# Kernel optimization log

Measured on AMD Instinct MI355X. Metric: run time of the kernel, lower is better.

Reference implementation:

```python
import math
import jax
import jax.numpy as jnp
from jax import lax

D_MODEL = 1024
BATCH = 16
SEQ = 2048
DEPTH = 2

CHUNK = 64
Q_BLOCK = 128
D_FF = 4 * D_MODEL
NORM_EPS = 1e-6

FOX_HEADS = 8
FOX_HEAD_DIM = D_MODEL // 16
FOX_W = FOX_HEADS * FOX_HEAD_DIM
FOX_F_BIAS_MEAN = 2.0
GDN_HEADS = 4
GDN_HEAD_DIM = D_MODEL // 8
GDN_W = GDN_HEADS * GDN_HEAD_DIM
GDN_CONV = 4
EVEN_SPLIT = (FOX_W, FOX_W, FOX_W, FOX_HEADS,
              GDN_W, GDN_W, GDN_W, GDN_HEADS, GDN_HEADS, GDN_W)
EVEN_IN = 3 * FOX_W + FOX_HEADS + 4 * GDN_W + 2 * GDN_HEADS

HGRN_EXPAND = 128
HGRN_HEADS = D_MODEL // HGRN_EXPAND
HGRN_HEAD_DIM = HGRN_EXPAND
ODD_IN = 4 * D_MODEL


def rms_norm(x, gain):
    xf = x.astype(jnp.float32)
    y = xf * lax.rsqrt(jnp.mean(xf * xf, axis=-1, keepdims=True) + NORM_EPS)
    return (y * gain.astype(jnp.float32)).astype(x.dtype)


def l2_normalize(x):
    xf = x.astype(jnp.float32)
    return xf * lax.rsqrt(jnp.sum(xf * xf, axis=-1, keepdims=True) + NORM_EPS)


def split_cols(z, sizes):
    out, start = [], 0
    for s in sizes:
        out.append(z[..., start:start + s])
        start += s
    return out


def causal_depthwise_conv(x, w):
    k_w, c = w.shape
    return lax.conv_general_dilated(
        x, w[:, None, :].astype(x.dtype), window_strides=(1,),
        padding=[(k_w - 1, 0)], dimension_numbers=("NWC", "WIO", "NWC"),
        feature_group_count=c)


def squared_relu_mlp(h, w1, w2):
    a = jax.nn.relu(h @ w1)
    return (a * a) @ w2


def forgetting_attention(q, k, v, f_logit):
    b, t, h, dh = q.shape
    c = jnp.cumsum(jax.nn.log_sigmoid(f_logit.astype(jnp.float32)), axis=1)
    c = c.transpose(0, 2, 1)
    scale = dh ** -0.5
    outs = []
    for i in range(t // Q_BLOCK):
        q0, q1 = i * Q_BLOCK, (i + 1) * Q_BLOCK
        s = jnp.einsum("bqhd,bkhd->bhqk", q[:, q0:q1], k[:, :q1]).astype(jnp.float32) * scale
        s = s + c[:, :, q0:q1, None] - c[:, :, None, :q1]
        mask = (q0 + jnp.arange(Q_BLOCK))[:, None] >= jnp.arange(q1)[None, :]
        s = jnp.where(mask, s, -jnp.inf)
        p = jax.nn.softmax(s, axis=-1).astype(v.dtype)
        outs.append(jnp.einsum("bhqk,bkhd->bqhd", p, v[:, :q1]))
    return jnp.concatenate(outs, axis=1)


def gated_delta_rule(q, k, v, log_alpha, beta):
    b, h, t, dk = q.shape
    dv = v.shape[-1]
    n = t // CHUNK
    rs = lambda a: a.reshape(b, h, n, CHUNK, *a.shape[3:])
    q = rs(q * dk ** -0.5)
    k, v = rs(k), rs(v)
    beta = rs(beta)
    g = jnp.cumsum(rs(log_alpha), axis=-1)
    idx = jnp.arange(CHUNK)
    causal = idx[:, None] >= idx[None, :]
    strict = idx[:, None] > idx[None, :]
    decay = jnp.exp(jnp.where(causal, g[..., :, None] - g[..., None, :], -jnp.inf))
    k_beta = k * beta[..., None]
    a_mat = jnp.where(strict, jnp.einsum("bhnck,bhndk->bhncd", k_beta, k) * decay, 0.0)
    eye = jnp.eye(CHUNK, dtype=jnp.float32)
    rhs = jnp.concatenate([v * beta[..., None], k_beta * jnp.exp(g)[..., None]], axis=-1)
    wu = lax.linalg.triangular_solve(eye + a_mat, rhs, left_side=True, lower=True,
                                     unit_diagonal=True)
    u, w = wu[..., :dv], wu[..., dv:]
    qk = jnp.where(causal, jnp.einsum("bhnck,bhndk->bhncd", q, k) * decay, 0.0)
    q_dec = q * jnp.exp(g)[..., None]
    g_last = g[..., -1]
    k_dec = k * jnp.exp(g_last[..., None] - g)[..., None]

    def step(s_state, xs):
        qk_i, q_dec_i, k_dec_i, u_i, w_i, gl_i = xs
        v_new = u_i - jnp.einsum("bhck,bhkv->bhcv", w_i, s_state)
        o = (jnp.einsum("bhck,bhkv->bhcv", q_dec_i, s_state)
             + jnp.einsum("bhcd,bhdv->bhcv", qk_i, v_new))
        s_state = (s_state * jnp.exp(gl_i)[..., None, None]
                   + jnp.einsum("bhck,bhcv->bhkv", k_dec_i, v_new))
        return s_state, o

    xs = tuple(jnp.moveaxis(a, 2, 0) for a in (qk, q_dec, k_dec, u, w, g_last))
    s0 = jnp.zeros((b, h, dk, dv), jnp.float32)
    _, o = lax.scan(step, s0, xs)
    return jnp.moveaxis(o, 0, 2).reshape(b, h, t, dv)


def hgrn2_recurrence(q, k, i_val, log_f):
    b, h, t, dk = q.shape
    dv = i_val.shape[-1]
    n = t // CHUNK
    rs = lambda a: a.reshape(b, h, n, CHUNK, a.shape[-1])
    q, k, i_val = rs(q), rs(k), rs(i_val)
    bcum = jnp.cumsum(rs(log_f), axis=-2)
    b_last = bcum[..., -1, :]
    q_dec = q * jnp.exp(bcum)
    k_dec = k * jnp.exp(b_last[..., None, :] - bcum)
    idx = jnp.arange(CHUNK)
    causal = (idx[:, None] >= idx[None, :])[:, :, None]

    def step(s_state, xs):
        q_i, k_i, v_i, b_i, q_dec_i, k_dec_i, bl_i = xs
        diff = b_i[:, :, :, None, :] - b_i[:, :, None, :, :]
        dec = jnp.exp(jnp.where(causal, diff, -jnp.inf))
        a_mat = jnp.einsum("bhtk,bhsk,bhtsk->bhts", q_i, k_i, dec)
        o = (jnp.einsum("bhtk,bhkv->bhtv", q_dec_i, s_state)
             + jnp.einsum("bhts,bhsv->bhtv", a_mat, v_i))
        s_state = (s_state * jnp.exp(bl_i)[..., None]
                   + jnp.einsum("bhsk,bhsv->bhkv", k_dec_i, v_i))
        return s_state, o

    xs = tuple(jnp.moveaxis(a, 2, 0) for a in (q, k, i_val, bcum, q_dec, k_dec, b_last))
    s0 = jnp.zeros((b, h, dk, dv), jnp.float32)
    _, o = lax.scan(step, s0, xs)
    return jnp.moveaxis(o, 0, 2).reshape(b, h, t, dv)


def fox_gdn_mixer(h, w_in, fox_q_norm, fox_k_norm, fox_f_bias, gdn_conv, gdn_A_log,
                  gdn_dt_bias, gdn_o_norm, w_out):
    b, t, _ = h.shape
    z = h @ w_in
    fq, fk, fv, ff, gq, gk, gv, gb, ga, gg = split_cols(z, EVEN_SPLIT)
    fq = rms_norm(fq.reshape(b, t, FOX_HEADS, FOX_HEAD_DIM), fox_q_norm)
    fk = rms_norm(fk.reshape(b, t, FOX_HEADS, FOX_HEAD_DIM), fox_k_norm)
    fv = fv.reshape(b, t, FOX_HEADS, FOX_HEAD_DIM)
    fox_o = forgetting_attention(fq, fk, fv, ff + fox_f_bias)
    fox_o = fox_o.reshape(b, t, FOX_W).astype(h.dtype)
    conv = jax.nn.silu(causal_depthwise_conv(jnp.concatenate([gq, gk, gv], axis=-1), gdn_conv))
    cq, ck, cv = split_cols(conv, (GDN_W, GDN_W, GDN_W))
    to_heads = lambda a: a.reshape(b, t, GDN_HEADS, GDN_HEAD_DIM).transpose(0, 2, 1, 3)
    q = to_heads(l2_normalize(cq.reshape(b, t, GDN_HEADS, GDN_HEAD_DIM)).reshape(b, t, GDN_W))
    k = to_heads(l2_normalize(ck.reshape(b, t, GDN_HEADS, GDN_HEAD_DIM)).reshape(b, t, GDN_W))
    v = to_heads(cv.astype(jnp.float32))
    beta = jax.nn.sigmoid(gb.astype(jnp.float32)).transpose(0, 2, 1)
    log_alpha = (-jnp.exp(gdn_A_log.astype(jnp.float32))
                 * jax.nn.softplus(ga.astype(jnp.float32) + gdn_dt_bias.astype(jnp.float32)))
    gdn_o = gated_delta_rule(q, k, v, log_alpha.transpose(0, 2, 1), beta)
    gdn_o = gdn_o.transpose(0, 2, 1, 3)
    gate = jax.nn.silu(gg.astype(jnp.float32)).reshape(b, t, GDN_HEADS, GDN_HEAD_DIM)
    gdn_o = (rms_norm(gdn_o, gdn_o_norm) * gate).reshape(b, t, GDN_W).astype(h.dtype)
    return jnp.concatenate([fox_o, gdn_o], axis=-1) @ w_out


def hgrn2_mixer(h, w_in, lower_bound, o_norm, w_out):
    b, t, _ = h.shape
    z = h @ w_in
    zq, zf, zi, zg = split_cols(z, (D_MODEL, D_MODEL, D_MODEL, D_MODEL))
    q = jax.nn.silu(zq.astype(jnp.float32))
    f = lower_bound + (1.0 - lower_bound) * jax.nn.sigmoid(zf.astype(jnp.float32))
    k = 1.0 - f
    log_f = jnp.log(f)
    to_heads = lambda a: a.reshape(b, t, HGRN_HEADS, HGRN_HEAD_DIM).transpose(0, 2, 1, 3)
    o = hgrn2_recurrence(to_heads(q), to_heads(k), to_heads(zi.astype(jnp.float32)),
                         to_heads(log_f))
    o = o.transpose(0, 2, 1, 3)
    gate = jax.nn.silu(zg.astype(jnp.float32)).reshape(b, t, HGRN_HEADS, HGRN_HEAD_DIM)
    o = (rms_norm(o, o_norm) * gate).reshape(b, t, D_MODEL).astype(h.dtype)
    return o @ w_out


def setup_inputs(seed: int = 0) -> dict:
    key = jax.random.key(seed)
    ks = jax.random.split(key, 24)
    f32 = jnp.float32

    def dense(k, fan_in, fan_out):
        return jax.random.normal(k, (fan_in, fan_out), f32) * fan_in ** -0.5

    def gain(k, n):
        return 1.0 + 0.1 * jax.random.normal(k, (n,), f32)

    dt = jnp.exp(jax.random.uniform(ks[8], (GDN_HEADS,), f32, math.log(1e-3), math.log(1e-1)))
    return {
        "x": jax.random.normal(ks[0], (BATCH, SEQ, D_MODEL), f32),
        "l0_mix_norm": gain(ks[1], D_MODEL),
        "l0_w_in": dense(ks[2], D_MODEL, EVEN_IN),
        "l0_fox_q_norm": gain(ks[3], FOX_HEAD_DIM),
        "l0_fox_k_norm": gain(ks[4], FOX_HEAD_DIM),
        "l0_fox_f_bias": FOX_F_BIAS_MEAN + 0.1 * jax.random.normal(ks[5], (FOX_HEADS,), f32),
        "l0_gdn_conv": jax.random.normal(ks[6], (GDN_CONV, 3 * GDN_W), f32) * GDN_CONV ** -0.5,
        "l0_gdn_A_log": jnp.log(jax.random.uniform(ks[7], (GDN_HEADS,), f32, 1.0, 16.0)),
        "l0_gdn_dt_bias": dt + jnp.log(-jnp.expm1(-dt)),
        "l0_gdn_o_norm": gain(ks[9], GDN_HEAD_DIM),
        "l0_w_out": dense(ks[10], FOX_W + GDN_W, D_MODEL),
        "l0_ffn_norm": gain(ks[11], D_MODEL),
        "l0_w_ff1": dense(ks[12], D_MODEL, D_FF),
        "l0_w_ff2": dense(ks[13], D_FF, D_MODEL),
        "l1_mix_norm": gain(ks[14], D_MODEL),
        "l1_w_in": dense(ks[15], D_MODEL, ODD_IN),
        "l1_hgrn_o_norm": gain(ks[16], HGRN_HEAD_DIM),
        "l1_w_out": dense(ks[17], D_MODEL, D_MODEL),
        "l1_ffn_norm": gain(ks[18], D_MODEL),
        "l1_w_ff1": dense(ks[19], D_MODEL, D_FF),
        "l1_w_ff2": dense(ks[20], D_FF, D_MODEL),
        "hgrn_lb_logits": 0.5 * jax.random.normal(ks[21], (DEPTH, D_MODEL), f32),
    }


def reference(x, l0_mix_norm, l0_w_in, l0_fox_q_norm, l0_fox_k_norm, l0_fox_f_bias,
              l0_gdn_conv, l0_gdn_A_log, l0_gdn_dt_bias, l0_gdn_o_norm, l0_w_out,
              l0_ffn_norm, l0_w_ff1, l0_w_ff2, l1_mix_norm, l1_w_in, l1_hgrn_o_norm,
              l1_w_out, l1_ffn_norm, l1_w_ff1, l1_w_ff2, hgrn_lb_logits):
    lb_soft = jax.nn.softmax(hgrn_lb_logits.astype(jnp.float32), axis=0)
    lower_bounds = jnp.cumsum(lb_soft, axis=0) - lb_soft[0]
    layers = (
        dict(mix_norm=l0_mix_norm, ffn_norm=l0_ffn_norm, w_ff1=l0_w_ff1, w_ff2=l0_w_ff2),
        dict(mix_norm=l1_mix_norm, ffn_norm=l1_ffn_norm, w_ff1=l1_w_ff1, w_ff2=l1_w_ff2),
    )
    for l in range(DEPTH):
        p = layers[l]
        h = rms_norm(x, p["mix_norm"])
        if l % 2 == 0:
            mix = fox_gdn_mixer(h, l0_w_in, l0_fox_q_norm, l0_fox_k_norm, l0_fox_f_bias,
                                l0_gdn_conv, l0_gdn_A_log, l0_gdn_dt_bias, l0_gdn_o_norm,
                                l0_w_out)
        else:
            mix = hgrn2_mixer(h, l1_w_in, lower_bounds[l], l1_hgrn_o_norm, l1_w_out)
        x = x + mix.astype(x.dtype)
        x = x + squared_relu_mlp(rms_norm(x, p["ffn_norm"]), p["w_ff1"], p["w_ff2"]).astype(x.dtype)
    return x
```

## Files before the change

### kernel.hip

```cpp
#include <hip/hip_runtime.h>
#include <hip/hip_cooperative_groups.h>
#include <cstdio>
#include <cstdint>
namespace cg = cooperative_groups;
__device__ __forceinline__ int lane_id_() { int l; asm volatile("v_mbcnt_lo_u32_b32 %0, -1, 0\n\tv_mbcnt_hi_u32_b32 %0, -1, %0" : "=v"(l)); return l; }
#define TIDX(wv_) ((wv_) * 64 + lane_id_())
namespace pg8 {
#define PG8_LAS __attribute__((address_space(3)))
typedef unsigned short bf16_t;
typedef short bf16x8 __attribute__((ext_vector_type(8)));
typedef float f32x4 __attribute__((ext_vector_type(4)));
typedef unsigned u32x4 __attribute__((ext_vector_type(4)));
constexpr int BM = 256, BK = 64, HALF = 128, HTB = HALF * BK * 2  , STAGE_BYTES = 8 * HTB, NXCD = 8, WGM = 8;

__host__ __device__ __forceinline__ int lds_byte(int r, int c) { const int st = (r >> 4) * 2 + (c >> 5), rr = r & 15, cc = c & 31, ob = rr * 64 + cc * 2; return st * 1024 + (ob ^ (((ob >> 9) & 1) << 5)); }
__host__ __device__ __forceinline__ void stage_rc(int b, int& R, int& C) { const int st = b / 1024, sb = b % 1024, swz = sb ^ (((sb >> 9) & 1) << 5); R = (st >> 1) * 16 + swz / 64; C = (st & 1) * 32 + (swz % 64) / 2; }
__host__ __device__ __forceinline__ int perm32(int rho) { const int n = rho >> 4, i = rho & 15; return 8 * (i >> 2) + 4 * n + (i & 3); }

struct Unit { int pm, pn; };
struct Gemm { const bf16_t* A; const bf16_t* Bt; int M, N, K; };

struct StaticOrder {
    int nM, nN, nwg, G, c, wgm;
    __host__ __device__ void init(int M, int N, int G_, int c_, int wgm_ = WGM) { nM = M / BM; nN = N / BM; nwg = nM * nN; G = G_; c = c_; wgm = wgm_; }
// ... 52 lines not shown
        if (wr == 1) PG8_BAR;
        PG8_WAIT_V(2); PG8_BAR;
        PG8_STAGE(PG8_SB(1, 0), cB + kstep, voffB); PG8_STAGE(PG8_SA(1, 0), cA + kstep, voffA); PG8_STAGE(PG8_SB(1, 1), cB + hstep + kstep, voffB);
        PG8_WAIT_V(6); PG8_BAR;
    } else {
        PG8_STAGE(PG8_SB(0, 0), cB, voffB); PG8_STAGE(PG8_SA(0, 0), cA, voffA); PG8_STAGE(PG8_SB(0, 1), cB + hstep, voffB); PG8_STAGE(PG8_SA(0, 1), cA + hstep, voffA);
        if (wr == 1) PG8_BAR;
        PG8_WAIT_V(4); PG8_BAR;
        PG8_STAGE(PG8_SB(1, 0), cB + kstep, voffB); PG8_STAGE(PG8_SA(1, 0), cA + kstep, voffA); PG8_STAGE(PG8_SB(1, 1), cB + hstep + kstep, voffB);
        PG8_WAIT_V(6); PG8_BAR;
    }
    for (;;) {
        const bool has_next = S.next(ui + 1, nxt);
        const char* nA = has_next ? (const char*)g.A + (size_t)nxt.pm * tstep : cA; const char* nB = has_next ? (const char*)g.Bt + (size_t)nxt.pn * tstep : cB;
        for (int t = 0; t < nt; t += 2) {
            const bool last = (t == nt - 2);
            const char* a1 = cA + (size_t)(t + 1) * kstep;
            const char* a2 = last ? nA : cA + (size_t)(t + 2) * kstep; const char* b2 = last ? nB : cB + (size_t)(t + 2) * kstep;
            const char* a3 = a2 + kstep; const char* b3 = b2 + kstep;
            if (last && has_next) S.a_ready(nxt);
            if constexpr (SP2) {
            PG8_LDB(B0, 0, 0); PG8_LDB(B1, 0, 1); PG8_SCHED; PG8_LDA(At, 0, 0); PG8_STAGE(PG8_SA(1, 1), a1 + hstep, voffA);
            PG8_WAIT_V(8); PG8_WAIT_L(0); PG8_BAR; PG8_MMA(0, 0, At, B0); PG8_MMA(0, 1, At, B1); PG8_BAR; PG8_SCHED;
            PG8_LDA(At, 0, 1); PG8_STAGE(PG8_SB(0, 0), b2, voffB); PG8_STAGE(PG8_SB(0, 1), b2 + hstep, voffB); PG8_STAGE(PG8_SA(0, 0), a2, voffA);
            PG8_WAIT_V(8); PG8_WAIT_L(0); PG8_BAR; PG8_MMA(1, 0, At, B0); PG8_MMA(1, 1, At, B1); PG8_BAR; PG8_SCHED;
            PG8_LDB(B0, 1, 0); PG8_LDB(B1, 1, 1); PG8_SCHED; PG8_LDA(At, 1, 0); PG8_STAGE(PG8_SA(0, 1), a2 + hstep, voffA);
            PG8_WAIT_V(8); PG8_WAIT_L(0); PG8_BAR; PG8_MMA(0, 0, At, B0); PG8_MMA(0, 1, At, B1); PG8_BAR; PG8_SCHED;
            PG8_LDA(At, 1, 1); PG8_STAGE(PG8_SB(1, 0), b3, voffB); PG8_STAGE(PG8_SB(1, 1), b3 + hstep, voffB); PG8_STAGE(PG8_SA(1, 0), a3, voffA);
            PG8_WAIT_V(8); PG8_WAIT_L(0); PG8_BAR; PG8_MMA(1, 0, At, B0); PG8_MMA(1, 1, At, B1); PG8_BAR; PG8_SCHED;
            } else {
            PG8_LDB(B0, 0, 0); PG8_SCHED; PG8_LDA(At, 0, 0); PG8_STAGE(PG8_SA(1, 1), a1 + hstep, voffA);
            PG8_WAIT_L(8); PG8_BAR; PG8_WAIT_L(0); PG8_MMA(0, 0, At, B0); PG8_BAR; PG8_SCHED;
            PG8_LDB(B1, 0, 1); PG8_STAGE(PG8_SB(0, 0), b2, voffB);
            PG8_BAR; PG8_WAIT_L(0); PG8_MMA(0, 1, At, B1); PG8_BAR;
            PG8_LDA(At, 0, 1); PG8_STAGE(PG8_SA(0, 0), a2, voffA);
            PG8_BAR; PG8_WAIT_L(0); PG8_MMA(1, 0, At, B0); PG8_BAR; PG8_SCHED;
            PG8_STAGE(PG8_SB(0, 1), b2 + hstep, voffB);
            PG8_WAIT_V(6); PG8_BAR; PG8_MMA(1, 1, At, B1); PG8_BAR;
            PG8_LDB(B0, 1, 0); PG8_SCHED; PG8_LDA(At, 1, 0); PG8_STAGE(PG8_SA(0, 1), a2 + hstep, voffA);
            PG8_WAIT_L(8); PG8_BAR; PG8_WAIT_L(0); PG8_MMA(0, 0, At, B0); PG8_BAR; PG8_SCHED;
            PG8_LDB(B1, 1, 1); PG8_STAGE(PG8_SB(1, 0), b3, voffB);
            PG8_BAR; PG8_WAIT_L(0); PG8_MMA(0, 1, At, B1); PG8_BAR;
            PG8_LDA(At, 1, 1); PG8_STAGE(PG8_SA(1, 0), a3, voffA);
            PG8_BAR; PG8_WAIT_L(0); PG8_MMA(1, 0, At, B0); PG8_BAR; PG8_SCHED;
            PG8_STAGE(PG8_SB(1, 1), b3 + hstep, voffB);
            PG8_WAIT_V(6); PG8_BAR; PG8_MMA(1, 1, At, B1); PG8_BAR;
            }
        }
        if constexpr (ALIGN_EPI) { if (wr == 0) PG8_BAR; }
        if constexpr (!Epi::AFTER_DRAIN) { E(acc, cur, wr, wc, fr, fq); S.done(cur); }
        if (!has_next) break;
#pragma unroll
        for (int a = 0; a < 2; ++a)
#pragma unroll
            for (int b = 0; b < 2; ++b)
#pragma unroll
                for (int m = 0; m < 4; ++m)
#pragma unroll
                    for (int n = 0; n < 2; ++n) acc[a][b][m][n] = (f32x4){0.f, 0.f, 0.f, 0.f};
        cur = nxt; cA = nA; cB = nB; ++ui;
        if constexpr (ALIGN_EPI) { if (wr == 1) PG8_BAR; }
    }
    PG8_WAIT_V(0);
    if constexpr (!ALIGN_EPI) { if (wr == 0) PG8_BAR; }
    PG8_BAR;
    if constexpr (Epi::AFTER_DRAIN) { E.fused(acc, cur, wr, wc, fr, fq, lds, wid, lane); S.done(cur); }
#undef PG8_SA
#undef PG8_SB
#undef PG8_STAGE
#undef PG8_LDA
#undef PG8_LDB
#undef PG8_MMA
#undef PG8_WAIT_V
#undef PG8_WAIT_L
#undef PG8_BAR
#undef PG8_SCHED
}
}
#define DI __device__ __forceinline__
typedef __attribute__((address_space(3))) float lds_f32_t;
typedef unsigned short bf16;
typedef float f32x4 __attribute__((ext_vector_type(4)));
typedef float f32x2 __attribute__((ext_vector_type(2)));
typedef float f32x16 __attribute__((ext_vector_type(16)));
typedef short bf16x8 __attribute__((ext_vector_type(8)));
typedef short s16x4 __attribute__((ext_vector_type(4)));
typedef unsigned u32x4 __attribute__((ext_vector_type(4)));
typedef __bf16 bf16x2_t __attribute__((ext_vector_type(2)));
#define MFMA32(a, b, c) __builtin_amdgcn_mfma_f32_32x32x16_bf16((a), (b), (c), 0, 0, 0)
#define LDS_FENCE() asm volatile("s_waitcnt lgkmcnt(0)" ::: "memory")

DI unsigned pk2(float lo, float hi) { f32x2 v = {lo, hi}; bf16x2_t b = __builtin_convertvector(v, bf16x2_t); return __builtin_bit_cast(unsigned, b); }
DI float bflo(unsigned u) { return __uint_as_float(u << 16); }
DI float bfhi(unsigned u) { return __uint_as_float(u & 0xffff0000u); }
DI float bf2f(bf16 h) { return __uint_as_float((unsigned)h << 16); }
DI float wave_sum(float v) {
#pragma unroll
    for (int o = 1; o < 64; o <<= 1) v += __shfl_xor(v, o);
    return v;
}
DI float sigmoid_(float x) { return 1.f / (1.f + __expf(-x)); }
DI float silu_(float x) { return x / (1.f + __expf(-x)); }
DI float softplus_(float x) { return x > 20.f ? x : __logf(1.0f + __expf(x)); }
DI int crow(int reg, int h) { return (reg & 3) + 8 * (reg >> 2) + 4 * h; }

constexpr int BATCH = 16, SEQ = 2048, DM = 1024, M = BATCH * SEQ, FF = 4096, N0 = 3840;
constexpr float EPS = 1e-6f, LOG2E = 1.4426950408889634f;
constexpr size_t MiB = 1u << 20;
constexpr size_t WS_W0IN = 0, WS_W0OUT = 8 * MiB, WS_W0F1 = 10 * MiB, WS_W0F2 = 18 * MiB, WS_W1IN = 26 * MiB, WS_W1OUT = 34 * MiB, WS_W1F1 = 36 * MiB, WS_W1F2 = 44 * MiB;
constexpr size_t WS_MIX = 52 * MiB, WS_ZH = 116 * MiB, WS_SS = 372 * MiB, WS_C2 = 380 * MiB, WS_XB = 384 * MiB, WS_END = 512 * MiB;
constexpr size_t WS_PAR = 381 * MiB;
constexpr int P_QN = 0, P_KN = 64, P_FB = 128, P_CONV = 256, P_ALOG = 6400, P_DTB = 6404, P_GON = 6528, P_HON = 6656, P_LB = 6784, P_END = 8832;
constexpr size_t WS_BAR = 381 * MiB + 131072;
constexpr size_t SS_STRIDE = (size_t)M * 16;
constexpr int LDS_BYTES = 147456;
#ifndef WGM_WIDE
#define WGM_WIDE 4
#endif

constexpr int RS_OFF = 131072;
template <int ACT> struct EpiAct {
    static constexpr bool PERM = true, AFTER_DRAIN = false;
    bf16* O; int ldc; const float* par; const lds_f32_t* rs; mutable int ui;
    DI void operator()(const f32x4 (&acc)[2][2][4][2], const pg8::Unit& u, int wr, int wc, int fr, int fq) const {
        const int row0 = u.pm * 256 + wr * 64 + fr, col0 = u.pn * 256 + wc * 32 + 8 * fq;
        float rsv[2][4];
#pragma unroll
        for (int ai = 0; ai < 2; ++ai)
#pragma unroll
            for (int m = 0; m < 4; ++m) rsv[ai][m] = rs[ui * 256 + ai * 128 + wr * 64 + m * 16 + fr];
        ++ui;
#pragma unroll
        for (int ai = 0; ai < 2; ++ai)
#pragma unroll
            for (int m = 0; m < 4; ++m) {
                const int row = row0 + ai * 128 + m * 16;
                const float r = rsv[ai][m];
                bf16* rowp = O + (size_t)row * ldc + col0;
                if (ACT == 2 && u.pn < 4) {
                    float ssq = 0.f;
#pragma unroll
                    for (int bj = 0; bj < 2; ++bj)
#pragma unroll
                        for (int n = 0; n < 2; ++n) { const f32x4 t = acc[ai][bj][m][n]; ssq += (t[0] * t[0] + t[1] * t[1]) + (t[2] * t[2] + t[3] * t[3]); }
                    ssq += __shfl_xor(ssq, 16); ssq += __shfl_xor(ssq, 32);
                    const float rn = r * rsqrtf(ssq * r * r * (1.0f / 64.0f) + EPS) * (u.pn < 2 ? 0.125f * LOG2E : 1.0f);
                    int fql = fq; asm volatile("" : "+v"(fql));
                    const float* gq = par + (u.pn < 2 ? P_QN : P_KN) + 8 * fql;
#pragma unroll
                    for (int bj = 0; bj < 2; ++bj) {
                        const f32x4 g0 = *(const f32x4*)(gq + bj * 32), g1 = *(const f32x4*)(gq + bj * 32 + 4);
                        const f32x4 v0 = acc[ai][bj][m][0] * rn * g0, v1 = acc[ai][bj][m][1] * rn * g1;
                        u32x4 w; w.x = pk2(v0[0], v0[1]); w.y = pk2(v0[2], v0[3]); w.z = pk2(v1[0], v1[1]); w.w = pk2(v1[2], v1[3]);
                        *(u32x4*)(rowp + bj * 128) = w;
                    }
                    continue;
                }
#pragma unroll
                for (int bj = 0; bj < 2; ++bj) {
                    f32x4 v0 = acc[ai][bj][m][0] * r, v1 = acc[ai][bj][m][1] * r;
                    if (ACT == 1) {
#pragma unroll
                        for (int e = 0; e < 4; ++e) { const float x0 = fmaxf(v0[e], 0.f), x1 = fmaxf(v1[e], 0.f); v0[e] = x0 * x0; v1[e] = x1 * x1; }
                    }
                    u32x4 w; w.x = pk2(v0[0], v0[1]); w.y = pk2(v0[2], v0[3]); w.z = pk2(v1[0], v1[1]); w.w = pk2(v1[2], v1[3]);
                    *(u32x4*)(rowp + bj * 128) = w;
                }
            }
    }
};
template <bool FINISHED, class Sched> DI void rs_table_build(unsigned char* lds, const float* ss, const Sched& S, const int wv_) {
    int tid = TIDX(wv_); asm volatile("" : "+v"(tid));
    float* rs = (float*)(lds + RS_OFF);
    const int r = tid & 255, par = tid >> 8;
    pg8::Unit u; bool ok[4]; int rowk[4];
#pragma unroll
    for (int k = 0; k < 4; ++k) { ok[k] = S.next(2 * k + par, u); rowk[k] = (ok[k] ? u.pm : 0) * 256 + r; }
    if (FINISHED) {
        float v[4];
#pragma unroll
        for (int k = 0; k < 4; ++k) v[k] = ss[rowk[k]];
#pragma unroll
        for (int k = 0; k < 4; ++k) if (ok[k]) rs[(2 * k + par) * 256 + r] = v[k];
    } else {
        f32x4 p4[4][4];
#pragma unroll
        for (int k = 0; k < 4; ++k) { const f32x4* p = (const f32x4*)(ss + (size_t)rowk[k] * 16); p4[k][0] = p[0]; p4[k][1] = p[1]; p4[k][2] = p[2]; p4[k][3] = p[3]; }
#pragma unroll
        for (int k = 0; k < 4; ++k) {
            const f32x4 a = p4[k][0], b = p4[k][1], c = p4[k][2], d = p4[k][3];
            const float sm = ((a.x + a.y) + (a.z + a.w)) + ((b.x + b.y) + (b.z + b.w)) + ((c.x + c.y) + (c.z + c.w)) + ((d.x + d.y) + (d.z + d.w));
            if (ok[k]) rs[(2 * k + par) * 256 + r] = rsqrtf(sm * (1.0f / 1024.0f) + EPS);
        }
    }
    __syncthreads();
}
template <bool BASE_BF16, bool OUT_F32> struct EpiRes {
    static constexpr bool PERM = true, AFTER_DRAIN = false;
    const void* base; float* out; bf16* xb; float* ss_out;
    DI void operator()(const f32x4 (&acc)[2][2][4][2], const pg8::Unit& u, int wr, int wc, int fr, int fq) const {
        const int row0 = u.pm * 256 + wr * 64 + fr, col0 = u.pn * 256 + wc * 32 + 8 * fq;
#pragma unroll
        for (int ai = 0; ai < 2; ++ai) {
            f32x4 bb[4][2][2];
#pragma unroll
            for (int m = 0; m < 4; ++m)
#pragma unroll
                for (int bj = 0; bj < 2; ++bj) {
                    const size_t off = (size_t)(row0 + ai * 128 + m * 16) * 1024 + col0 + bj * 128;
                    if (BASE_BF16) {
                        const u32x4 w = *(const u32x4*)((const bf16*)base + off);
                        bb[m][bj][0] = (f32x4){bflo(w[0]), bfhi(w[0]), bflo(w[1]), bfhi(w[1])}; bb[m][bj][1] = (f32x4){bflo(w[2]), bfhi(w[2]), bflo(w[3]), bfhi(w[3])};
                    } else {
                        bb[m][bj][0] = *(const f32x4*)((const float*)base + off); bb[m][bj][1] = *(const f32x4*)((const float*)base + off + 4);
                    }
                }
            __builtin_amdgcn_sched_barrier(0);
#pragma unroll
            for (int m = 0; m < 4; ++m) {
                const int row = row0 + ai * 128 + m * 16;
                float s = 0.f;
#pragma unroll
                for (int bj = 0; bj < 2; ++bj) {
                    const size_t off = (size_t)row * 1024 + col0 + bj * 128;
                    const f32x4 v0 = acc[ai][bj][m][0] + bb[m][bj][0], v1 = acc[ai][bj][m][1] + bb[m][bj][1];
                    if (OUT_F32) { *(f32x4*)(out + off) = v0; *(f32x4*)(out + off + 4) = v1; }
                    else {
                        s += ((v0[0] * v0[0] + v0[1] * v0[1]) + (v0[2] * v0[2] + v0[3] * v0[3])) + ((v1[0] * v1[0] + v1[1] * v1[1]) + (v1[2] * v1[2] + v1[3] * v1[3]));
                        u32x4 w; w.x = pk2(v0[0], v0[1]); w.y = pk2(v0[2], v0[3]); w.z = pk2(v1[0], v1[1]); w.w = pk2(v1[2], v1[3]); *(u32x4*)(xb + off) = w;
                    }
                }
                if (!OUT_F32) { s += __shfl_xor(s, 16); s += __shfl_xor(s, 32); if (fq == 0) ss_out[(size_t)row * 16 + u.pn * 4 + wc] = s; }
            }
            __builtin_amdgcn_sched_barrier(0);
        }
    }
};

DI int src_col0(int n) {
    if (n < 1024) { const int tile = n >> 8, c = n & 255, half = c >> 7, wc = (c >> 5) & 3, dl = c & 31; return (tile >> 1) * 512 + ((tile & 1) * 4 + wc) * 64 + half * 32 + dl; }
    return n < 1536 ? n : n < 3072 ? n + 8 : n < 3584 ? n + 16 : n < 3592 ? n - 3584 + 1536 : n < 3600 ? n - 3592 + 3080 : -1;
}
DI int fox_col(int which, int h, int d) { return which * 512 + 256 * (h >> 2) + (d >> 5) * 128 + 32 * (h & 3) + (d & 31); }
template <bool MAP> DI void transpose_item(const float* __restrict__ W, int K, int Nsrc, int Ndst, const float* __restrict__ gain, bf16* __restrict__ WT, float* scr, int item, int lane) {
    const int nblk = Ndst / 32, kb = item / nblk, nb = item % nblk, k0 = 64 * kb, n0 = 32 * nb;
    const int n = n0 + (lane & 31), sc = MAP ? src_col0(n) : n;
    float vals[32];
#pragma unroll
    for (int i = 0; i < 32; ++i) {
        const int kk = 2 * i + (lane >> 5); float v = 0.f;
        if (sc >= 0) v = W[(size_t)(k0 + kk) * Nsrc + sc];
        vals[i] = v;
    }
#pragma unroll
    for (int i = 0; i < 32; ++i) {
        const int kk = 2 * i + (lane >> 5); float v = vals[i];
        if (gain) v *= gain[k0 + kk];
        scr[kk * 33 + (lane & 31)] = v;
    }
    LDS_FENCE();
    const int c = lane & 7;
#pragma unroll
    for (int j = 0; j < 4; ++j) {
        const int nn = (lane >> 3) + 8 * j; const float* s = scr + (8 * c) * 33 + nn;
        u32x4 o; o.x = pk2(s[0 * 33], s[1 * 33]); o.y = pk2(s[2 * 33], s[3 * 33]); o.z = pk2(s[4 * 33], s[5 * 33]); o.w = pk2(s[6 * 33], s[7 * 33]);
        *(u32x4*)(WT + (size_t)(n0 + nn) * K + k0 + 8 * c) = o;
    }
    LDS_FENCE();
}

struct Args { const float* in[22]; float* out; unsigned char* ws; };

DI void p0_prologue(const Args& a, unsigned char* lds, const int wv_) {
    int tid = TIDX(wv_); asm volatile("" : "+v"(tid)); const int lane = tid & 63, wave = __builtin_amdgcn_readfirstlane(tid >> 6), gw = blockIdx.x * 8 + wave, NGW = gridDim.x * 8;
    float* scr = (float*)(lds + wave * 16384);
    unsigned char* ws = a.ws;
    constexpr int I0 = 16 * (N0 / 32), I_O = 16 * 32, I_1 = 16 * 128, I_2 = 64 * 32;
    constexpr int NITEMS = I0 + I_O + I_1 + I_2 + I_1 + I_O + I_1 + I_2;
    for (int it = gw; it < NITEMS; it += NGW) {
        int r = it;
        if (r < I0) { transpose_item<true>(a.in[2], 1024, 3600, N0, a.in[1], (bf16*)(ws + WS_W0IN), scr, r, lane); continue; } r -= I0;
        if (r < I_O) { transpose_item<false>(a.in[10], 1024, 1024, 1024, nullptr, (bf16*)(ws + WS_W0OUT), scr, r, lane); continue; } r -= I_O;
        if (r < I_1) { transpose_item<false>(a.in[12], 1024, 4096, 4096, a.in[11], (bf16*)(ws + WS_W0F1), scr, r, lane); continue; } r -= I_1;
        if (r < I_2) { transpose_item<false>(a.in[13], 4096, 1024, 1024, nullptr, (bf16*)(ws + WS_W0F2), scr, r, lane); continue; } r -= I_2;
        if (r < I_1) { transpose_item<false>(a.in[15], 1024, 4096, 4096, a.in[14], (bf16*)(ws + WS_W1IN), scr, r, lane); continue; } r -= I_1;
        if (r < I_O) { transpose_item<false>(a.in[17], 1024, 1024, 1024, nullptr, (bf16*)(ws + WS_W1OUT), scr, r, lane); continue; } r -= I_O;
        if (r < I_1) { transpose_item<false>(a.in[19], 1024, 4096, 4096, a.in[18], (bf16*)(ws + WS_W1F1), scr, r, lane); continue; } r -= I_1;
        transpose_item<false>(a.in[20], 4096, 1024, 1024, nullptr, (bf16*)(ws + WS_W1F2), scr, r, lane);
    }
    if (blockIdx.x == 0) {
        float* P = (float*)(ws + WS_PAR);
        for (int i = tid; i < P_END; i += 512) {
            float v = 0.f;
            if (i < 64) v = a.in[3][i]; else if (i < 128) v = a.in[4][i - 64]; else if (i < 136) v = a.in[5][i - 128];
            else if (i >= P_CONV && i < P_CONV + 6144) v = a.in[6][i - P_CONV];
            else if (i >= P_ALOG && i < P_ALOG + 4) v = a.in[7][i - P_ALOG]; else if (i >= P_DTB && i < P_DTB + 4) v = a.in[8][i - P_DTB];
            else if (i >= P_GON && i < P_GON + 128) v = a.in[9][i - P_GON]; else if (i >= P_HON && i < P_HON + 128) v = a.in[16][i - P_HON];
            else if (i >= P_LB) v = a.in[21][i - P_LB];
            P[i] = v;
        }
    }
    const float* x = a.in[0]; bf16* XB = (bf16*)(ws + WS_XB); float* SS = (float*)(ws + WS_SS);
    for (int m0 = gw; m0 < M; m0 += 2 * NGW) {
        const int m1 = m0 + NGW; const bool has1 = m1 < M;
        const f32x4* xr0 = (const f32x4*)(x + (size_t)m0 * DM) + lane; const f32x4* xr1 = (const f32x4*)(x + (size_t)(has1 ? m1 : m0) * DM) + lane;
        f32x4 v0[4], v1[4]; float s0 = 0.f, s1 = 0.f;
#pragma unroll
        for (int j = 0; j < 4; ++j) { v0[j] = xr0[64 * j]; v1[j] = xr1[64 * j]; }
#pragma unroll
        for (int j = 0; j < 4; ++j) {
            s0 += (v0[j].x * v0[j].x + v0[j].y * v0[j].y) + (v0[j].z * v0[j].z + v0[j].w * v0[j].w);
            s1 += (v1[j].x * v1[j].x + v1[j].y * v1[j].y) + (v1[j].z * v1[j].z + v1[j].w * v1[j].w);
        }
#pragma unroll
        for (int o = 1; o < 64; o <<= 1) { s0 += __shfl_xor(s0, o); s1 += __shfl_xor(s1, o); }
        unsigned long long* o80 = (unsigned long long*)(XB + (size_t)m0 * DM) + lane;
#pragma unroll
        for (int j = 0; j < 4; ++j) o80[64 * j] = (unsigned long long)pk2(v0[j].x, v0[j].y) | ((unsigned long long)pk2(v0[j].z, v0[j].w) << 32);
        if (lane == 0) SS[m0] = rsqrtf(s0 * (1.0f / 1024.0f) + EPS);
        if (has1) {
            unsigned long long* o81 = (unsigned long long*)(XB + (size_t)m1 * DM) + lane;
#pragma unroll
            for (int j = 0; j < 4; ++j) o81[64 * j] = (unsigned long long)pk2(v1[j].x, v1[j].y) | ((unsigned long long)pk2(v1[j].z, v1[j].w) << 32);
            if (lane == 0) SS[m1] = rsqrtf(s1 * (1.0f / 1024.0f) + EPS);
        }
    }
}

DI void fox_prep(const Args& a, const int wv_) {
    int tid = TIDX(wv_); asm volatile("" : "+v"(tid)); const int lane = tid & 63, wave = __builtin_amdgcn_readfirstlane(tid >> 6), gw = blockIdx.x * 8 + wave, NGW = gridDim.x * 8;
    bf16* Z = (bf16*)(a.ws + WS_ZH); float* C2 = (float*)(a.ws + WS_C2);
    for (int it = gw; it < 128; it += NGW) {
        const int b = it >> 3, h = it & 7; const float bias = ((const float*)(a.ws + WS_PAR))[P_FB + h];
        float loc[32]; float run = 0.f;
#pragma unroll
        for (int i = 0; i < 32; ++i) {
            const int t = 32 * lane + i; const float x = bf2f(Z[((size_t)b * SEQ + t) * N0 + 3584 + h]) + bias;
            const float ls = fminf(x, 0.f) - __logf(1.0f + __expf(-fabsf(x))); run += ls; loc[i] = run;
        }
        float incl = run;
#pragma unroll
        for (int o = 1; o < 64; o <<= 1) { const float y = __shfl_up(incl, o); if (lane >= o) incl += y; }
        const float excl = incl - run;
#pragma unroll
        for (int i = 0; i < 32; ++i) C2[(size_t)it * SEQ + 32 * lane + i] = (loc[i] + excl) * LOG2E;
    }
}

constexpr int LDK = 72;
DI void fox_unit(const bf16* __restrict__ Z, const float* __restrict__ C2, bf16* __restrict__ MIX, int b, int h, int qb, unsigned char* lds, const int wv_) {
    int tid = TIDX(wv_); asm volatile("" : "+v"(tid)); const int lane = tid & 63, r = lane & 31, hh = lane >> 5, w = tid >> 6;
    bf16* Ks0 = (bf16*)lds; bf16* Vt0 = (bf16*)(lds + 18432); float* C2s = (float*)(lds + 36864); float* AS = (float*)(lds + 45056) + w * 32;
    const int q0 = qb * 256, nT = (q0 + 256) / 64;
    const size_t rowbase = (size_t)b * SEQ;
    const float* c2g = C2 + (size_t)(b * 8 + h) * SEQ;
    {
        float cv[4];
#pragma unroll
        for (int k = 0; k < 4; ++k) { const int i = tid + 512 * k; cv[k] = i < q0 + 256 ? c2g[i] : 0.f; }
#pragma unroll
        for (int k = 0; k < 4; ++k) { const int i = tid + 512 * k; if (i < q0 + 256) C2s[i] = -cv[k]; }
    }
    const int qrow = q0 + 32 * w + r;
    bf16x8 qr[4];
#pragma unroll
    for (int ks = 0; ks < 4; ++ks) qr[ks] = *(const bf16x8*)(Z + (rowbase + qrow) * N0 + fox_col(0, h, ks * 16 + hh * 8));
    float m_run = -INFINITY, l_run = 0.f;
    f32x16 o0, o1;
#pragma unroll
    for (int i = 0; i < 16; ++i) { o0[i] = 0.f; o1[i] = 0.f; }
    const int kr = tid >> 3, ch = tid & 7;
    const bf16* kvp = Z + (rowbase + kr) * N0 + fox_col(1, h, ch * 8);
    const int voff = 1024 + h * 64 + ch * 8 - fox_col(1, h, ch * 8);
    u32x4 kv = *(const u32x4*)kvp, vv = *(const u32x4*)(kvp + voff);
    {
        *(u32x4*)(Ks0 + kr * LDK + ch * 8) = kv;
#pragma unroll
        for (int e = 0; e < 8; ++e) Vt0[(ch * 8 + e) * LDK + (kr ^ (ch << 3))] = (bf16)(vv[e >> 1] >> (16 * (e & 1)));
        if (1 < nT) { const bf16* np = kvp + (size_t)64 * N0; kv = *(const u32x4*)np; vv = *(const u32x4*)(np + voff); }
    }
    __syncthreads();
    for (int jt = 0; jt < nT; ++jt) {
        const bf16* Ks = Ks0 + (jt & 1) * 4608; const bf16* Vt = Vt0 + (jt & 1) * 4608;
        if (jt + 1 < nT) {
            bf16* Kn = Ks0 + ((jt + 1) & 1) * 4608; bf16* Vn = Vt0 + ((jt + 1) & 1) * 4608;
            *(u32x4*)(Kn + kr * LDK + ch * 8) = kv;
#pragma unroll
            for (int e = 0; e < 8; ++e) Vn[(ch * 8 + e) * LDK + (kr ^ (ch << 3))] = (bf16)(vv[e >> 1] >> (16 * (e & 1)));
            if (jt + 2 < nT) { const bf16* np = kvp + (size_t)(jt + 2) * 64 * N0; kv = *(const u32x4*)np; vv = *(const u32x4*)(np + voff); }
        }
        const int kv0 = jt * 64;
        if (kv0 <= q0 + 32 * w + 31) {
            f32x16 p0, p1;
#pragma unroll
            for (int g = 0; g < 4; ++g) {
                const f32x4 c0v = *(const f32x4*)(C2s + kv0 + 8 * g + 4 * hh), c1v = *(const f32x4*)(C2s + kv0 + 32 + 8 * g + 4 * hh);
#pragma unroll
                for (int e = 0; e < 4; ++e) { p0[4 * g + e] = c0v[e]; p1[4 * g + e] = c1v[e]; }
            }
#pragma unroll
            for (int ks = 0; ks < 4; ++ks) {
                const bf16x8 a0 = *(const bf16x8*)(Ks + r * LDK + ks * 16 + hh * 8);
                const bf16x8 a1 = *(const bf16x8*)(Ks + (32 + r) * LDK + ks * 16 + hh * 8);
                p0 = MFMA32(a0, qr[ks], p0); p1 = MFMA32(a1, qr[ks], p1);
            }
            float mt = -INFINITY;
            const bool need_mask = kv0 + 63 > q0 + 32 * w;
#pragma unroll
            for (int g = 0; g < 4; ++g) {
#pragma unroll
                for (int e = 0; e < 4; ++e) {
                    const int i = 4 * g + e, kvi = kv0 + 8 * g + 4 * hh + e;
                    float s0 = p0[i], s1 = p1[i];
                    if (need_mask) { if (kvi > qrow) s0 = -INFINITY; if (kvi + 32 > qrow) s1 = -INFINITY; }
                    p0[i] = s0; p1[i] = s1; mt = fmaxf(mt, fmaxf(s0, s1));
                }
            }
            mt = fmaxf(mt, __shfl_xor(mt, 32));
            const float m_new = fmaxf(m_run, mt);
            const float alpha = __builtin_amdgcn_exp2f(m_run - m_new);
            m_run = m_new;
            float ps = 0.f;
#pragma unroll
            for (int i = 0; i < 16; ++i) { p0[i] = __builtin_amdgcn_exp2f(p0[i] - m_new); p1[i] = __builtin_amdgcn_exp2f(p1[i] - m_new); ps += p0[i] + p1[i]; }
            l_run = l_run * alpha + ps;
            if (hh == 0) AS[r] = alpha;
            LDS_FENCE();
#pragma unroll
            for (int i = 0; i < 16; ++i) { const float al = AS[crow(i, hh)]; o0[i] *= al; o1[i] *= al; }
            bf16x8 pa[4];
#pragma unroll
            for (int s = 0; s < 2; ++s) {
                u32x4 t0, t1;
#pragma unroll
                for (int e = 0; e < 4; ++e) { t0[e] = pk2(p0[8 * s + 2 * e], p0[8 * s + 2 * e + 1]); t1[e] = pk2(p1[8 * s + 2 * e], p1[8 * s + 2 * e + 1]); }
                pa[s] = __builtin_bit_cast(bf16x8, t0); pa[2 + s] = __builtin_bit_cast(bf16x8, t1);
            }
#pragma unroll
            for (int k4 = 0; k4 < 4; ++k4) {
                const int half = k4 >> 1, s = k4 & 1;
                const int ca = 32 * half + 16 * s + 4 * hh, cb = ca + 8, sw0 = (r >> 3) << 3, sw1 = (4 + (r >> 3)) << 3;
                const bf16* vr0 = Vt + r * LDK; const bf16* vr1 = Vt + (32 + r) * LDK;
                const s16x4 lo0 = *(const s16x4*)(vr0 + (ca ^ sw0)), hi0 = *(const s16x4*)(vr0 + (cb ^ sw0));
                const s16x4 lo1 = *(const s16x4*)(vr1 + (ca ^ sw1)), hi1 = *(const s16x4*)(vr1 + (cb ^ sw1));
                const bf16x8 vf0 = __builtin_shufflevector(lo0, hi0, 0, 1, 2, 3, 4, 5, 6, 7);
                const bf16x8 vf1 = __builtin_shufflevector(lo1, hi1, 0, 1, 2, 3, 4, 5, 6, 7);
                o0 = MFMA32(pa[k4], vf0, o0); o1 = MFMA32(pa[k4], vf1, o1);
            }
            LDS_FENCE();
        }
        __syncthreads();
    }
    const float l_tot = l_run + __shfl_xor(l_run, 32);
    if (hh == 0) AS[r] = 1.0f / l_tot;
    LDS_FENCE();
#pragma unroll
    for (int i = 0; i < 16; ++i) {
        const float inv = AS[crow(i, hh)]; const size_t row = rowbase + q0 + 32 * w + crow(i, hh);
        bf16* op = MIX + row * 1024 + h * 64 + r;
        op[0] = (bf16)(pk2(o0[i] * inv, 0.f) & 0xffffu); op[32] = (bf16)(pk2(o1[i] * inv, 0.f) & 0xffffu);
    }
    __syncthreads();
}


typedef __attribute__((address_space(3))) unsigned char lds_u8;
typedef __attribute__((address_space(3))) float lds_f32;
DI void norm_gate_store(const float* Of, const float* gain, const bf16* gate_row0, size_t gate_pitch, bf16* out_row0, int tid) {
    const int t = tid >> 3, seg = tid & 7;
    const f32x4* op = (const f32x4*)(Of + t * 128 + seg * 16);
    f32x4 o[4]; float ss = 0.f;
#pragma unroll
    for (int q = 0; q < 4; ++q) { o[q] = op[q]; ss += (o[q][0] * o[q][0] + o[q][1] * o[q][1]) + (o[q][2] * o[q][2] + o[q][3] * o[q][3]); }
    ss += __shfl_xor(ss, 1); ss += __shfl_xor(ss, 2); ss += __shfl_xor(ss, 4);
    const float rn = rsqrtf(ss * (1.0f / 128.0f) + EPS);
    const u32x4* gp = (const u32x4*)(gate_row0 + (size_t)t * gate_pitch + seg * 16);
    const u32x4 ga = gp[0], gb = gp[1];
    const f32x4* gn = (const f32x4*)(gain + seg * 16);
    u32x4 w0, w1;
#pragma unroll
    for (int q = 0; q < 4; ++q) {
        const f32x4 g4 = gn[q];
        const unsigned gw0 = q < 2 ? ga[2 * q] : gb[2 * q - 4], gw1 = q < 2 ? ga[2 * q + 1] : gb[2 * q - 3];
        const float y0 = o[q][0] * rn * g4[0] * silu_(bflo(gw0)), y1 = o[q][1] * rn * g4[1] * silu_(bfhi(gw0));
        const float y2 = o[q][2] * rn * g4[2] * silu_(bflo(gw1)), y3 = o[q][3] * rn * g4[3] * silu_(bfhi(gw1));
        if (q < 2) { w0[2 * q] = pk2(y0, y1); w0[2 * q + 1] = pk2(y2, y3); } else { w1[2 * q - 4] = pk2(y0, y1); w1[2 * q - 3] = pk2(y2, y3); }
    }
    u32x4* dst = (u32x4*)(out_row0 + (size_t)t * 1024 + seg * 16);
    dst[0] = w0; dst[1] = w1;
}

#define MFMA16(a, b, c) __builtin_amdgcn_mfma_f32_16x16x32_bf16((a), (b), (c), 0, 0, 0)
constexpr int LDH = 136, LDW = 68;
constexpr int G_QH = 0, G_KH = 17408, G_U = 0, G_VH = 34816, G_WT = 34816, G_A = 52224, G_NW = 68608, G_QD = 84992, G_KD = 101376, G_AI = 117760, G_SM = 125952;
DI bf16 f2bf(float x) { return (bf16)(pk2(x, 0.f) & 0xffffu); }
DI float dpp_xor1(float v) { return __int_as_float(__builtin_amdgcn_update_dpp(0, __float_as_int(v), 0xB1, 0xF, 0xF, true)); }
DI void norm_gate_store_pre(const float* Of, const f32x4 (&gn)[4], u32x4 ga, u32x4 gb, bf16* out_row0, int tid) {
    const int t = tid >> 3, seg = tid & 7;
    const f32x4* op = (const f32x4*)(Of + t * 128 + seg * 16);
    f32x4 o[4]; float ss = 0.f;
#pragma unroll
    for (int q = 0; q < 4; ++q) { o[q] = op[q]; ss += (o[q][0] * o[q][0] + o[q][1] * o[q][1]) + (o[q][2] * o[q][2] + o[q][3] * o[q][3]); }
    ss += __shfl_xor(ss, 1); ss += __shfl_xor(ss, 2); ss += __shfl_xor(ss, 4);
    const float rn = rsqrtf(ss * (1.0f / 128.0f) + EPS);
    u32x4 w0, w1;
#pragma unroll
    for (int q = 0; q < 4; ++q) {
        const f32x4 g4 = gn[q];
        const unsigned gw0 = q < 2 ? ga[2 * q] : gb[2 * q - 4], gw1 = q < 2 ? ga[2 * q + 1] : gb[2 * q - 3];
        const float y0 = o[q][0] * rn * g4[0] * silu_(bflo(gw0)), y1 = o[q][1] * rn * g4[1] * silu_(bfhi(gw0));
        const float y2 = o[q][2] * rn * g4[2] * silu_(bflo(gw1)), y3 = o[q][3] * rn * g4[3] * silu_(bfhi(gw1));
        if (q < 2) { w0[2 * q] = pk2(y0, y1); w0[2 * q + 1] = pk2(y2, y3); } else { w1[2 * q - 4] = pk2(y0, y1); w1[2 * q - 3] = pk2(y2, y3); }
    }
    u32x4* dst = (u32x4*)(out_row0 + (size_t)t * 1024 + seg * 16);
    dst[0] = w0; dst[1] = w1;
}
constexpr int SL_NW = 0, SL_QD = 16384, SL_KD = 32768, SL_AI = 49152, SL_UB = 55296, SL_BYTES = 71680, SL_FIRST = 1872;
DI unsigned char* gdn_slot(unsigned char* ws, int idx) { return idx < SL_FIRST ? ws + WS_XB + (size_t)idx * SL_BYTES : ws + WS_ZH + 240 * MiB + (size_t)(idx - SL_FIRST) * SL_BYTES; }
constexpr size_t WS_EGL = 381 * MiB + 262144;

DI void gdn_prep_unit(const Args& a, int idx, unsigned char* lds, const int wv_) {
    const int ch = idx & 31, h = (idx >> 5) & 3, b = idx >> 7, t0 = ch * 64;
    const bf16* Z = (const bf16*)(a.ws + WS_ZH);
    bf16* QH = (bf16*)(lds + G_QH); bf16* KH = (bf16*)(lds + G_KH); bf16* VH = (bf16*)(lds + G_VH); bf16* WT = (bf16*)(lds + G_WT); float* U = (float*)(lds + G_U); float* Am = (float*)(lds + G_A);
    unsigned char* NW = lds + G_NW; unsigned char* QD = lds + G_QD; unsigned char* KD = lds + G_KD; unsigned char* AI = lds + G_AI;
    float* Gs = (float*)(lds + G_SM); float* BETA = Gs + 64; float* EG = Gs + 128; float* BE = Gs + 192;
    int tl = TIDX(wv_); asm volatile("" : "+v"(tl));
    const int lane = tl & 63, w = tl >> 6, c0 = 2 * lane;
    const float* PAR = (const float*)(a.ws + WS_PAR); const float* convw = PAR + P_CONV;
    const float negA = -__expf(PAR[P_ALOG + h]), dtb = PAR[P_DTB + h];
    float qn[8][2], kn[8][2];
    float cwa[3][4][2];
#pragma unroll
    for (int ten = 0; ten < 3; ++ten)
#pragma unroll
        for (int jj = 0; jj < 4; ++jj) { cwa[ten][jj][0] = convw[jj * 1536 + ten * 512 + h * 128 + c0]; cwa[ten][jj][1] = convw[jj * 1536 + ten * 512 + h * 128 + c0 + 1]; }
#pragma unroll
    for (int ten = 0; ten < 3; ++ten) {
        float cw[4][2];
#pragma unroll
        for (int jj = 0; jj < 4; ++jj) { cw[jj][0] = cwa[ten][jj][0]; cw[jj][1] = cwa[ten][jj][1]; }
        unsigned pre[11];
#pragma unroll
        for (int rr = 0; rr < 11; ++rr) {
            const int t = t0 + 8 * w - 3 + rr; const int tc = t < 0 ? 0 : t;
            const unsigned u = *(const unsigned*)(Z + ((size_t)b * SEQ + tc) * N0 + 1536 + ten * 512 + h * 128 + c0);
            pre[rr] = t < 0 ? 0u : u;
        }
#pragma unroll
        for (int rr = 0; rr < 8; ++rr) {
            float y0 = 0.f, y1 = 0.f;
#pragma unroll
            for (int jj = 0; jj < 4; ++jj) { y0 += cw[jj][0] * bflo(pre[rr + jj]); y1 += cw[jj][1] * bfhi(pre[rr + jj]); }
            y0 = silu_(y0); y1 = silu_(y1);
            const int t = 8 * w + rr;
            if (ten < 2) {
                const float ss = wave_sum(y0 * y0 + y1 * y1); float sc = rsqrtf(ss + EPS);
                if (ten == 0) sc *= 0.08838834764831845f;
                y0 *= sc; y1 *= sc;
                if (ten == 0) { qn[rr][0] = y0; qn[rr][1] = y1; *(unsigned*)(QH + t * LDH + c0) = pk2(y0, y1); }
                else { kn[rr][0] = y0; kn[rr][1] = y1; *(unsigned*)(KH + t * LDH + c0) = pk2(y0, y1); }
            } else {
                *(unsigned*)(VH + t * LDH + c0) = pk2(y0, y1);
            }
        }
    }
    if (w == 0) {
        const size_t m = (size_t)b * SEQ + t0 + lane;
        const float gb = bf2f(Z[m * N0 + 3592 + h]), ga = bf2f(Z[m * N0 + 3596 + h]);
        float la = negA * softplus_(ga + dtb);
#pragma unroll
        for (int o = 1; o < 64; o <<= 1) { const float y = __shfl_up(la, o); if (lane >= o) la += y; }
        const float be = sigmoid_(gb), eg = __expf(la);
        Gs[lane] = la; BETA[lane] = be; EG[lane] = eg; BE[lane] = be * eg;
        if (lane == 63) ((float*)(a.ws + WS_EGL))[idx] = eg;
    }
    __syncthreads();
    {
        const int fr = lane & 15, fq = lane >> 4, tb = w >> 1;
#pragma unroll
        for (int si = 0; si < 2; ++si) {
            const int sb = 2 * (w & 1) + si; f32x4 akk = {0.f, 0.f, 0.f, 0.f}, aqk = {0.f, 0.f, 0.f, 0.f};
#pragma unroll
            for (int kk = 0; kk < 4; ++kk) {
                const bf16x8 kt = *(const bf16x8*)(KH + (16 * tb + fr) * LDH + kk * 32 + fq * 8);
                const bf16x8 qt = *(const bf16x8*)(QH + (16 * tb + fr) * LDH + kk * 32 + fq * 8);
                const bf16x8 ks_ = *(const bf16x8*)(KH + (16 * sb + fr) * LDH + kk * 32 + fq * 8);
                akk = MFMA16(kt, ks_, akk); aqk = MFMA16(qt, ks_, aqk);
            }
#pragma unroll
            for (int jj = 0; jj < 4; ++jj) {
                const int t = 16 * tb + 4 * fq + jj, s2 = 16 * sb + fr;
                const float dec = __expf(fminf(Gs[t] - Gs[s2], 0.f));
                Am[(s2 & 1) * 2048 + t * 32 + (s2 >> 1)] = s2 < t ? BETA[t] * akk[jj] * dec : 0.f;
                const float qkv = s2 <= t ? aqk[jj] * dec : 0.f;
                const int x = s2 & 15, hp = (x >> 2) & 1, j = ((x >> 3) << 2) | (x & 3);
                const int off = ((((t >> 5) * 4 + (s2 >> 4)) * 64) + hp * 32 + (t & 31)) * 16 + j * 2;
// ... 596 lines not shown
```

Before: 2.405 ms.

## Use nontemporal epilogue stores, simplify rs-table build, drop V-tile LDS swizzle

GEMM epilogue stores of bf16 outputs become nontemporal stores, meant to avoid polluting cache with streamed outputs. The RMS scale table builder is restructured to load and write per unit inside one loop instead of batching all loads first, trading load batching for lower register use. The XOR swizzle on the transposed V tile in the FoX attention kernel is removed, which simplifies addressing but may bring back LDS bank conflicts on the transposed writes. These are several unrelated changes whose effects could offset each other.

```diff
diff --git a/kernel.hip b/kernel.hip
--- a/kernel.hip
+++ b/kernel.hip
@@ -228,7 +228,7 @@
                         const f32x4 g0 = *(const f32x4*)(gq + bj * 32), g1 = *(const f32x4*)(gq + bj * 32 + 4);
                         const f32x4 v0 = acc[ai][bj][m][0] * rn * g0, v1 = acc[ai][bj][m][1] * rn * g1;
                         u32x4 w; w.x = pk2(v0[0], v0[1]); w.y = pk2(v0[2], v0[3]); w.z = pk2(v1[0], v1[1]); w.w = pk2(v1[2], v1[3]);
-                        *(u32x4*)(rowp + bj * 128) = w;
+                        __builtin_nontemporal_store(w, (u32x4*)(rowp + bj * 128));
                     }
                     continue;
                 }
@@ -240,7 +240,7 @@
                         for (int e = 0; e < 4; ++e) { const float x0 = fmaxf(v0[e], 0.f), x1 = fmaxf(v1[e], 0.f); v0[e] = x0 * x0; v1[e] = x1 * x1; }
                     }
                     u32x4 w; w.x = pk2(v0[0], v0[1]); w.y = pk2(v0[2], v0[3]); w.z = pk2(v1[0], v1[1]); w.w = pk2(v1[2], v1[3]);
-                    *(u32x4*)(rowp + bj * 128) = w;
+                    __builtin_nontemporal_store(w, (u32x4*)(rowp + bj * 128));
                 }
             }
     }
@@ -249,24 +249,19 @@
     int tid = TIDX(wv_); asm volatile("" : "+v"(tid));
     float* rs = (float*)(lds + RS_OFF);
     const int r = tid & 255, par = tid >> 8;
-    pg8::Unit u; bool ok[4]; int rowk[4];
-#pragma unroll
-    for (int k = 0; k < 4; ++k) { ok[k] = S.next(2 * k + par, u); rowk[k] = (ok[k] ? u.pm : 0) * 256 + r; }
-    if (FINISHED) {
-        float v[4];
-#pragma unroll
-        for (int k = 0; k < 4; ++k) v[k] = ss[rowk[k]];
-#pragma unroll
-        for (int k = 0; k < 4; ++k) if (ok[k]) rs[(2 * k + par) * 256 + r] = v[k];
-    } else {
-        f32x4 p4[4][4];
-#pragma unroll
-        for (int k = 0; k < 4; ++k) { const f32x4* p = (const f32x4*)(ss + (size_t)rowk[k] * 16); p4[k][0] = p[0]; p4[k][1] = p[1]; p4[k][2] = p[2]; p4[k][3] = p[3]; }
-#pragma unroll
-        for (int k = 0; k < 4; ++k) {
-            const f32x4 a = p4[k][0], b = p4[k][1], c = p4[k][2], d = p4[k][3];
-            const float sm = ((a.x + a.y) + (a.z + a.w)) + ((b.x + b.y) + (b.z + b.w)) + ((c.x + c.y) + (c.z + c.w)) + ((d.x + d.y) + (d.z + d.w));
-            if (ok[k]) rs[(2 * k + par) * 256 + r] = rsqrtf(sm * (1.0f / 1024.0f) + EPS);
+    pg8::Unit u;
+#pragma unroll
+    for (int k = 0; k < 4; ++k) {
+        const int i = 2 * k + par;
+        if (S.next(i, u)) {
+            const int row = u.pm * 256 + r;
+            if (FINISHED) rs[i * 256 + r] = ss[row];
+            else {
+                const f32x4* p = (const f32x4*)(ss + (size_t)row * 16);
+                const f32x4 a = p[0], b = p[1], c = p[2], d = p[3];
+                const float sm = ((a.x + a.y) + (a.z + a.w)) + ((b.x + b.y) + (b.z + b.w)) + ((c.x + c.y) + (c.z + c.w)) + ((d.x + d.y) + (d.z + d.w));
+                rs[i * 256 + r] = rsqrtf(sm * (1.0f / 1024.0f) + EPS);
+            }
         }
     }
     __syncthreads();
@@ -452,7 +447,7 @@
     {
         *(u32x4*)(Ks0 + kr * LDK + ch * 8) = kv;
 #pragma unroll
-        for (int e = 0; e < 8; ++e) Vt0[(ch * 8 + e) * LDK + (kr ^ (ch << 3))] = (bf16)(vv[e >> 1] >> (16 * (e & 1)));
+        for (int e = 0; e < 8; ++e) Vt0[(ch * 8 + e) * LDK + kr] = (bf16)(vv[e >> 1] >> (16 * (e & 1)));
         if (1 < nT) { const bf16* np = kvp + (size_t)64 * N0; kv = *(const u32x4*)np; vv = *(const u32x4*)(np + voff); }
     }
     __syncthreads();
@@ -462,7 +457,7 @@
             bf16* Kn = Ks0 + ((jt + 1) & 1) * 4608; bf16* Vn = Vt0 + ((jt + 1) & 1) * 4608;
             *(u32x4*)(Kn + kr * LDK + ch * 8) = kv;
 #pragma unroll
-            for (int e = 0; e < 8; ++e) Vn[(ch * 8 + e) * LDK + (kr ^ (ch << 3))] = (bf16)(vv[e >> 1] >> (16 * (e & 1)));
+            for (int e = 0; e < 8; ++e) Vn[(ch * 8 + e) * LDK + kr] = (bf16)(vv[e >> 1] >> (16 * (e & 1)));
             if (jt + 2 < nT) { const bf16* np = kvp + (size_t)(jt + 2) * 64 * N0; kv = *(const u32x4*)np; vv = *(const u32x4*)(np + voff); }
         }
         const int kv0 = jt * 64;
@@ -515,10 +510,10 @@
 #pragma unroll
             for (int k4 = 0; k4 < 4; ++k4) {
                 const int half = k4 >> 1, s = k4 & 1;
-                const int ca = 32 * half + 16 * s + 4 * hh, cb = ca + 8, sw0 = (r >> 3) << 3, sw1 = (4 + (r >> 3)) << 3;
-                const bf16* vr0 = Vt + r * LDK; const bf16* vr1 = Vt + (32 + r) * LDK;
-                const s16x4 lo0 = *(const s16x4*)(vr0 + (ca ^ sw0)), hi0 = *(const s16x4*)(vr0 + (cb ^ sw0));
-                const s16x4 lo1 = *(const s16x4*)(vr1 + (ca ^ sw1)), hi1 = *(const s16x4*)(vr1 + (cb ^ sw1));
+                const bf16* vb0 = Vt + r * LDK + 32 * half + 16 * s + 4 * hh;
+                const bf16* vb1 = Vt + (32 + r) * LDK + 32 * half + 16 * s + 4 * hh;
+                const s16x4 lo0 = *(const s16x4*)vb0, hi0 = *(const s16x4*)(vb0 + 8);
+                const s16x4 lo1 = *(const s16x4*)vb1, hi1 = *(const s16x4*)(vb1 + 8);
                 const bf16x8 vf0 = __builtin_shufflevector(lo0, hi0, 0, 1, 2, 3, 4, 5, 6, 7);
                 const bf16x8 vf1 = __builtin_shufflevector(lo1, hi1, 0, 1, 2, 3, 4, 5, 6, 7);
                 o0 = MFMA32(pa[k4], vf0, o0); o1 = MFMA32(pa[k4], vf1, o1);
```

New measurement: 2.388 ms. About the same (-0.7%).
